# Kernel optimization log

Measured on AMD Instinct MI355X. Metric: run time of the kernel, lower is better.

The kernel has to match this reference:

```python
import math
import jax, jax.numpy as jnp
from jax import lax
import numpy as np

D_MODEL = 1024
BATCH = 8
SEQ = 2048
DEPTH = 2
DEC_BATCH = 32
DEC_SEQ = 4
PAST_LEN = 8192

N_EVEN = (DEPTH + 1) // 2
N_ODD = DEPTH // 2
CONV_CH_A = D_MODEL // 2
CONV_CH_B = D_MODEL // 2
IN_AB = 2 * CONV_CH_A + 3 * CONV_CH_B
KA = 31
KB = 3
KF = 3
HEAD_DIM = 64
N_HEADS = D_MODEL // HEAD_DIM
D_FF = ((8 * D_MODEL // 3 + 255) // 256) * 256
BRANCHES = ((128, 1), (512, 4), (2048, 16))
MAX_WINDOW = 2048
Q_BLOCK = 128
RMS_EPS = 1e-6
LN_EPS = 1e-5


def rms_norm(x, g):
    xf = x.astype(jnp.float32)
    y = xf * lax.rsqrt(jnp.mean(xf * xf, axis=-1, keepdims=True) + RMS_EPS)
    return (y * g.astype(jnp.float32)).astype(x.dtype)


def causal_dwconv(x, state, w):
    k = w.shape[0]
    xp = jnp.concatenate([state.astype(x.dtype), x], axis=1)
    y = lax.conv_general_dilated(xp, w.astype(x.dtype)[:, None, :], (1,), 'VALID',
                                 dimension_numbers=('NWC', 'WIO', 'NWC'),
                                 feature_group_count=x.shape[-1])
    return y, xp[:, xp.shape[1] - (k - 1):]


def conv_mixers(h, st_a, st_b, w_in, wa, ba, lg, lb, wb, w_out):
    z = h @ w_in
    ca, cb = CONV_CH_A, CONV_CH_B
    glu = z[..., :ca] * jax.nn.sigmoid(z[..., ca:2 * ca])
    a, st_a_new = causal_dwconv(glu, st_a, wa)
    af = (a + ba.astype(a.dtype)).astype(jnp.float32)
    mu = jnp.mean(af, axis=-1, keepdims=True)
    var = jnp.mean(jnp.square(af - mu), axis=-1, keepdims=True)
    an = (af - mu) * lax.rsqrt(var + LN_EPS) * lg.astype(jnp.float32) + lb.astype(jnp.float32)
    a_out = (an * jax.nn.sigmoid(an)).astype(h.dtype)
    o = 2 * ca
    gate_b = z[..., o:o + cb]
    gate_c = z[..., o + cb:o + 2 * cb]
    x_t = z[..., o + 2 * cb:o + 3 * cb]
    cbo, st_b_new = causal_dwconv(gate_c * x_t, st_b, wb)
    b_out = gate_b * cbo
    y = jnp.concatenate([a_out, b_out], axis=-1) @ w_out
    return y, st_a_new, st_b_new


def conv_ffn(h, st, w_in, wc, w_down):
    z = h @ w_in
    g, st_new = causal_dwconv(z[..., :D_FF], st, wc)
    return (jax.nn.silu(g) * z[..., D_FF:]) @ w_down, st_new


def alibi_slopes():
    return jnp.asarray(2.0 ** (-8.0 * np.arange(1, N_HEADS + 1) / N_HEADS), dtype=jnp.float32)


def qkv_split(h, w_qkv):
    b, t, _ = h.shape
    z = (h @ w_qkv).reshape(b, t, 3, N_HEADS, HEAD_DIM)
    return z[:, :, 0], z[:, :, 1], z[:, :, 2]


def dilated_branch_prompt(q, k, v, steps, dil, slopes):
    bsz, s_len, nh, hd = q.shape
    sd = s_len // dil
    qb = math.gcd(sd, Q_BLOCK)
    nb = sd // qb
    qf = q.astype(jnp.float32).reshape(bsz, nb, qb, dil, nh, hd)
    pad = ((0, 0), (steps, 0), (0, 0), (0, 0), (0, 0))
    kp = jnp.pad(k.astype(jnp.float32).reshape(bsz, sd, dil, nh, hd), pad)
    vp = jnp.pad(v.astype(jnp.float32).reshape(bsz, sd, dil, nh, hd), pad)
    start = jnp.arange(nb) * qb
    idx = start[:, None] + jnp.arange(qb + steps)[None, :]
    kb = kp[:, idx]
    vb = vp[:, idx]
    s = jnp.einsum('bnirhc,bnjrhc->bnrhij', qf, kb) * (1.0 / math.sqrt(hd))
    ii = jnp.arange(qb)[:, None]
    jj = jnp.arange(qb + steps)[None, :]
    rel = ii + steps - jj
    valid = (rel >= 0) & (rel <= steps) & ((start[:, None, None] + jj - steps) >= 0)[:, :, :]
    bias = -slopes[:, None, None] * (dil * rel).astype(jnp.float32)[None]
    s = jnp.where(valid[None, :, None, None], s + bias, -jnp.inf)
    m = jnp.max(s, axis=-1, keepdims=True)
    p = jnp.exp(s - m)
    l = jnp.sum(p, axis=-1)
    o = jnp.einsum('bnrhij,bnjrhc->bnirhc', p, vb)
    lt = jnp.transpose(l, (0, 1, 4, 2, 3))
    o = (o / lt[..., None]).reshape(bsz, s_len, nh, hd)
    lse = (jnp.transpose(m[..., 0], (0, 1, 4, 2, 3)) + jnp.log(lt)).reshape(bsz, s_len, nh)
    return o, lse


def dilated_branch_sample(q, kc, vc, buf_len, steps, dil, slopes):
    t = q.shape[1]
    hd = q.shape[-1]
    msteps = jnp.arange(steps + 1)
    idx = buf_len + jnp.arange(t)[:, None] - dil * msteps[None, :]
    valid = idx >= 0
    idxc = jnp.maximum(idx, 0)
    kg = kc.astype(jnp.float32)[:, idxc]
    vg = vc.astype(jnp.float32)[:, idxc]
    s = jnp.einsum('bthc,btmhc->bhtm', q.astype(jnp.float32), kg) * (1.0 / math.sqrt(hd))
    s = s - slopes[:, None, None] * (dil * msteps).astype(jnp.float32)[None, None, :]
    s = jnp.where(valid[None, None], s, -jnp.inf)
    m = jnp.max(s, axis=-1, keepdims=True)
    p = jnp.exp(s - m)
    l = jnp.sum(p, axis=-1)
    lt = jnp.transpose(l, (0, 2, 1))
    o = jnp.einsum('bhtm,btmhc->bthc', p, vg) / lt[..., None]
    lse = jnp.transpose(m[..., 0], (0, 2, 1)) + jnp.log(lt)
    return o, lse


def merge_branches(outs, lses):
    w = jax.nn.softmax(jnp.stack(lses, axis=0), axis=0)
    return jnp.sum(w[..., None] * jnp.stack(outs, axis=0), axis=0)


def dilated_attention_prompt(q, k, v, slopes):
    outs, lses = [], []
    for window, dil in BRANCHES:
        o, l = dilated_branch_prompt(q, k, v, window // dil, dil, slopes)
        outs.append(o)
        lses.append(l)
    return merge_branches(outs, lses)


def dilated_attention_sample(q, kc, vc, buf_len, slopes):
    outs, lses = [], []
    for window, dil in BRANCHES:
        o, l = dilated_branch_sample(q, kc, vc, buf_len, window // dil, dil, slopes)
        outs.append(o)
        lses.append(l)
    return merge_branches(outs, lses)


def setup_inputs(seed: int = 0) -> dict:
    key = jax.random.key(seed)
    ks = jax.random.split(key, 24)
    win_len = min(MAX_WINDOW, PAST_LEN)
    f32 = jnp.float32
    nrm = lambda k, shape, scale: jax.random.normal(k, shape, f32) * scale
    return {
        "x_prompt": nrm(ks[0], (BATCH, SEQ, D_MODEL), 1.0),
        "x_sample": nrm(ks[1], (DEC_BATCH, DEC_SEQ, D_MODEL), 1.0),
        "state_conv_a": nrm(ks[2], (N_EVEN, DEC_BATCH, KA - 1, CONV_CH_A), 0.5),
        "state_conv_b": nrm(ks[3], (N_EVEN, DEC_BATCH, KB - 1, CONV_CH_B), 1.0),
        "cache_k": nrm(ks[4], (N_ODD, DEC_BATCH, win_len, N_HEADS, HEAD_DIM), 1.0),
        "cache_v": nrm(ks[5], (N_ODD, DEC_BATCH, win_len, N_HEADS, HEAD_DIM), 1.0),
        "state_ffn": nrm(ks[6], (DEPTH, DEC_BATCH, KF - 1, D_FF), 1.0),
        "g_mix": 1.0 + nrm(ks[7], (DEPTH, D_MODEL), 0.02),
        "g_ffn": 1.0 + nrm(ks[8], (DEPTH, D_MODEL), 0.02),
        "g_final": 1.0 + nrm(ks[9], (D_MODEL,), 0.02),
        "w_in_ab": nrm(ks[10], (N_EVEN, D_MODEL, IN_AB), D_MODEL ** -0.5),
        "conv_a_w": nrm(ks[11], (N_EVEN, KA, CONV_CH_A), KA ** -0.5),
        "conv_a_b": nrm(ks[12], (N_EVEN, CONV_CH_A), 0.02),
        "ln_a_g": 1.0 + nrm(ks[13], (N_EVEN, CONV_CH_A), 0.02),
        "ln_a_b": nrm(ks[14], (N_EVEN, CONV_CH_A), 0.02),
        "conv_b_w": nrm(ks[15], (N_EVEN, KB, CONV_CH_B), KB ** -0.5),
        "w_out_ab": nrm(ks[16], (N_EVEN, CONV_CH_A + CONV_CH_B, D_MODEL), (CONV_CH_A + CONV_CH_B) ** -0.5),
        "w_qkv": nrm(ks[17], (N_ODD, D_MODEL, 3 * N_HEADS * HEAD_DIM), D_MODEL ** -0.5),
        "w_o": nrm(ks[18], (N_ODD, N_HEADS * HEAD_DIM, D_MODEL), (N_HEADS * HEAD_DIM) ** -0.5),
        "w_ffn_in": nrm(ks[19], (DEPTH, D_MODEL, 2 * D_FF), D_MODEL ** -0.5),
        "conv_f_w": nrm(ks[20], (DEPTH, KF, D_FF), KF ** -0.5),
        "w_down": nrm(ks[21], (DEPTH, D_FF, D_MODEL), D_FF ** -0.5),
    }


def reference(x_prompt, x_sample, state_conv_a, state_conv_b, cache_k, cache_v, state_ffn,
              g_mix, g_ffn, g_final, w_in_ab, conv_a_w, conv_a_b, ln_a_g, ln_a_b, conv_b_w, w_out_ab,
              w_qkv, w_o, w_ffn_in, conv_f_w, w_down):
    slopes = alibi_slopes()
    bp, bs = x_prompt.shape[0], x_sample.shape[0]
    buf_len = cache_k.shape[2]
    hp, hs = x_prompt, x_sample
    pa, sa, pb, sb, pk, sk, pv, sv, pf, sf = [], [], [], [], [], [], [], [], [], []
    for layer in range(DEPTH):
        i = layer // 2
        xn_p = rms_norm(hp, g_mix[layer])
        xn_s = rms_norm(hs, g_mix[layer])
        if layer % 2 == 0:
            za = jnp.zeros((bp, KA - 1, CONV_CH_A), hp.dtype)
            zb = jnp.zeros((bp, KB - 1, CONV_CH_B), hp.dtype)
            yp, na, nb_ = conv_mixers(xn_p, za, zb, w_in_ab[i], conv_a_w[i], conv_a_b[i],
                                      ln_a_g[i], ln_a_b[i], conv_b_w[i], w_out_ab[i])
            ys, ma, mb = conv_mixers(xn_s, state_conv_a[i], state_conv_b[i], w_in_ab[i], conv_a_w[i],
                                     conv_a_b[i], ln_a_g[i], ln_a_b[i], conv_b_w[i], w_out_ab[i])
            pa.append(na)
            pb.append(nb_)
            sa.append(ma)
            sb.append(mb)
        else:
            q, k, v = qkv_split(xn_p, w_qkv[i])
            att = dilated_attention_prompt(q, k, v, slopes)
            yp = att.reshape(bp, hp.shape[1], N_HEADS * HEAD_DIM).astype(hp.dtype) @ w_o[i]
            keep = min(MAX_WINDOW, k.shape[1])
            pk.append(k[:, k.shape[1] - keep:])
            pv.append(v[:, v.shape[1] - keep:])
            qs, ks_, vs_ = qkv_split(xn_s, w_qkv[i])
            kc = jnp.concatenate([cache_k[i].astype(ks_.dtype), ks_], axis=1)
            vc = jnp.concatenate([cache_v[i].astype(vs_.dtype), vs_], axis=1)
            att_s = dilated_attention_sample(qs, kc, vc, buf_len, slopes)
            ys = att_s.reshape(bs, hs.shape[1], N_HEADS * HEAD_DIM).astype(hs.dtype) @ w_o[i]
            sk.append(kc[:, kc.shape[1] - buf_len:])
            sv.append(vc[:, vc.shape[1] - buf_len:])
        hp = hp + yp
        hs = hs + ys
        zf = jnp.zeros((bp, KF - 1, D_FF), hp.dtype)
        fp, nfp = conv_ffn(rms_norm(hp, g_ffn[layer]), zf, w_ffn_in[layer], conv_f_w[layer], w_down[layer])
        fs, nfs = conv_ffn(rms_norm(hs, g_ffn[layer]), state_ffn[layer], w_ffn_in[layer], conv_f_w[layer], w_down[layer])
        hp = hp + fp
        hs = hs + fs
        pf.append(nfp)
        sf.append(nfs)
    y_prompt = rms_norm(hp, g_final)
    y_sample = rms_norm(hs, g_final)
    p_conv_a = jnp.stack(pa)
    s_conv_a = jnp.stack(sa)
    p_conv_b = jnp.stack(pb)
    s_conv_b = jnp.stack(sb)
    p_k = jnp.stack(pk)
    s_k = jnp.stack(sk)
    p_v = jnp.stack(pv)
    s_v = jnp.stack(sv)
    p_ffn = jnp.stack(pf)
    s_ffn = jnp.stack(sf)
    return (y_prompt, y_sample, p_conv_a, s_conv_a, p_conv_b, s_conv_b, p_k, s_k, p_v, s_v, p_ffn, s_ffn)
```

## Files before the change

kernel.hip:

```cpp
#include <hip/hip_runtime.h>
#include <hip/hip_cooperative_groups.h>
#include <cstdio>
#include <cstdint>
namespace cg = cooperative_groups;

#define LAS __attribute__((address_space(3)))
typedef unsigned short bf16_t;
typedef short bf16x8 __attribute__((ext_vector_type(8)));
typedef float f32x4 __attribute__((ext_vector_type(4)));
typedef float f32x2 __attribute__((ext_vector_type(2)));
typedef float f32x16 __attribute__((ext_vector_type(16)));
typedef unsigned u32x4 __attribute__((ext_vector_type(4)));
typedef unsigned u32x2 __attribute__((ext_vector_type(2)));
typedef short s16x4 __attribute__((ext_vector_type(4)));

constexpr int D = 1024, SEQ = 2048, NB = 8, MPR = NB * SEQ, NSB = 32, NST = 4, MSA = NSB * NST, MTOT = MPR + MSA, MPAD = 16640;
constexpr int DFF = 2816, NIN = 2560, CH = 512, NH = 16, HD = 64, LBUF = 2048, KA = 31;
constexpr int GAW = 1536;
constexpr float RMS_EPS = 1e-6f, LN_EPS = 1e-5f;
constexpr float LOG2E = 1.4426950408889634f;
constexpr float QSCALE = 0.125f * LOG2E;

constexpr size_t O_YP = 0;
constexpr size_t O_YS = O_YP + (size_t)MPR * D;
// ... 95 lines not shown
__device__ __forceinline__ float row_rstd(const float* ssq, int r, int fq) {
    float s;
    if (r < MPR) { const f32x4 p = *(const f32x4*)(ssq + (size_t)r * 64 + 4 * fq); s = (p.x + p.y) + (p.z + p.w); }
    else { const f32x4* pp = (const f32x4*)(ssq + (size_t)r * 64 + 16 * fq); const f32x4 p = (pp[0] + pp[1]) + (pp[2] + pp[3]); s = (p.x + p.y) + (p.z + p.w); }
    return __builtin_amdgcn_rsqf(fq_sum(s) * (1.0f / D) + RMS_EPS);
}

struct EpiInAB {
    static constexpr bool PERM = true, AFTER_DRAIN = false;
    bf16_t* GA; const float* ssq; float* out;
    __device__ __forceinline__ void operator()(const f32x4 (&acc)[2][2][4][2], const Unit& u, int wr, int wc, int fr, int fq) const {
        const int pn = u.pn, colw = wc * 32 + 8 * fq;
        float rsv[2][4];
#pragma unroll
        for (int ai = 0; ai < 2; ++ai)
#pragma unroll
            for (int m = 0; m < 4; ++m) rsv[ai][m] = row_rstd(ssq, u.pm * BM + ai * HALF + wr * 64 + m * 16 + fr, fq);
        asm volatile("" ::: "memory");
#pragma unroll
        for (int ai = 0; ai < 2; ++ai)
#pragma unroll
            for (int m = 0; m < 4; ++m) {
                const int r = u.pm * BM + ai * HALF + wr * 64 + m * 16 + fr;
                const float rs = rsv[ai][m];
                const f32x4 a0 = acc[ai][0][m][0] * rs, a1 = acc[ai][0][m][1] * rs, g0 = acc[ai][1][m][0] * rs, g1 = acc[ai][1][m][1] * rs;
                bf16_t* rowp = GA + (size_t)r * GAW;
                if (pn < 8) {
                    f32x4 v0, v1;
                    if (pn < 4) {
#pragma unroll
                        for (int i = 0; i < 4; ++i) { v0[i] = a0[i] * sigmoidf_(g0[i]); v1[i] = a1[i] * sigmoidf_(g1[i]); }
                    } else { v0 = a0 * g0; v1 = a1 * g1; }
                    const int cl = 128 * (pn & 3) + colw;
                    u32x4 w; w.x = cvt_pk_bf16(v0[0], v0[1]); w.y = cvt_pk_bf16(v0[2], v0[3]); w.z = cvt_pk_bf16(v1[0], v1[1]); w.w = cvt_pk_bf16(v1[2], v1[3]);
                    *(u32x4*)(rowp + (pn < 4 ? 0 : 512) + cl) = w;
                    const int keep = pn < 4 ? 30 : 2;
                    float* sp = nullptr;
                    if (r < MPR) { const int t = r & (SEQ - 1), b = r >> 11; if (t >= SEQ - keep) sp = out + (pn < 4 ? O_PCA : O_PCB) + ((size_t)(b * keep + (t - (SEQ - keep)))) * CH + cl; }
                    else if (r < MTOT) { const int rs_ = r - MPR, sb = rs_ >> 2, j = rs_ & 3; if (j >= NST - keep || keep == 30) sp = out + (pn < 4 ? O_SCA : O_SCB) + ((size_t)(sb * keep + (keep - NST + j))) * CH + cl; }
                    if (sp) { *(f32x4*)sp = v0; *(f32x4*)(sp + 4) = v1; }
                } else {
                    const int c = 1024 + 256 * (pn - 8) + colw;
                    u32x4 w; w.x = cvt_pk_bf16(a0[0], a0[1]); w.y = cvt_pk_bf16(a0[2], a0[3]); w.z = cvt_pk_bf16(a1[0], a1[1]); w.w = cvt_pk_bf16(a1[2], a1[3]);
                    *(u32x4*)(rowp + c) = w;
                    w.x = cvt_pk_bf16(g0[0], g0[1]); w.y = cvt_pk_bf16(g0[2], g0[3]); w.z = cvt_pk_bf16(g1[0], g1[1]); w.w = cvt_pk_bf16(g1[2], g1[3]);
                    *(u32x4*)(rowp + c + 128) = w;
                }
            }
    }
};
struct EpiResid {
    static constexpr bool PERM = true, AFTER_DRAIN = false;
    bf16_t* HB; float* ssq; int skip;
    __device__ __forceinline__ void operator()(const f32x4 (&acc)[2][2][4][2], const Unit& u, int wr, int wc, int fr, int fq) const {
        const int col0 = u.pn * BM + wc * 32 + 8 * fq;
        if (skip) { if (acc[0][0][0][0][0] == 1.2345e-30f) ssq[0] = 0.f; return; }
#pragma unroll
        for (int ai = 0; ai < 2; ++ai) {
            u32x4 bs[4][2];
#pragma unroll
            for (int m = 0; m < 4; ++m) { const int r = u.pm * BM + ai * HALF + wr * 64 + m * 16 + fr; const int rc = r < MTOT ? r : MTOT - 1;
#pragma unroll
                for (int bj = 0; bj < 2; ++bj) bs[m][bj] = *(const u32x4*)(HB + (size_t)rc * D + col0 + bj * HALF); }
            asm volatile("" ::: "memory");
#pragma unroll
            for (int m = 0; m < 4; ++m) {
                const int r = u.pm * BM + ai * HALF + wr * 64 + m * 16 + fr;
                float s = 0.f;
                if (r < MTOT) {
#pragma unroll
                    for (int bj = 0; bj < 2; ++bj) {
                        const u32x4 b = bs[m][bj];
                        const f32x4 v0 = (f32x4){bflo(b.x), bfhi(b.x), bflo(b.y), bfhi(b.y)} + acc[ai][bj][m][0];
                        const f32x4 v1 = (f32x4){bflo(b.z), bfhi(b.z), bflo(b.w), bfhi(b.w)} + acc[ai][bj][m][1];
                        s += ((v0[0] * v0[0] + v0[1] * v0[1]) + (v0[2] * v0[2] + v0[3] * v0[3])) + ((v1[0] * v1[0] + v1[1] * v1[1]) + (v1[2] * v1[2] + v1[3] * v1[3]));
                        u32x4 w; w.x = cvt_pk_bf16(v0[0], v0[1]); w.y = cvt_pk_bf16(v0[2], v0[3]); w.z = cvt_pk_bf16(v1[0], v1[1]); w.w = cvt_pk_bf16(v1[2], v1[3]);
                        *(u32x4*)(HB + (size_t)r * D + col0 + bj * HALF) = w;
                    }
                }
                s = fq_sum(s);
                if (fq == 0 && r < MTOT) ssq[(size_t)r * 64 + u.pn * 4 + wc] = s;
            }
        }
    }
};
template <int CTRL> __device__ __forceinline__ float dpp_f(float old, float src) {
    return __uint_as_float(__builtin_amdgcn_update_dpp(__float_as_uint(old), __float_as_uint(src), CTRL, 0xf, 0xf, false)); }
struct EpiFfn {
    static constexpr bool PERM = true, AFTER_DRAIN = false;
    LAS unsigned char* lds; bf16_t* U; float* SG; float* SU; const float* wcv; const float* ssq; float* out; const float* fst; int layer;
    __device__ __forceinline__ void operator()(const f32x4 (&acc)[2][2][4][2], const Unit& u, int wr, int wc, int fr, int fq) const {
        asm volatile("" : "+v"(fr), "+v"(fq));
        const int col = u.pn * 128 + wc * 32 + 8 * fq;
        f32x4 w0[2], w1[2], w2[2];
#pragma unroll
        for (int n = 0; n < 2; ++n) { w0[n] = *(const f32x4*)(wcv + col + 4 * n); w1[n] = *(const f32x4*)(wcv + DFF + col + 4 * n); w2[n] = *(const f32x4*)(wcv + 2 * DFF + col + 4 * n); }
        if (u.pm >= MPR / BM) {
#pragma unroll
            for (int ai = 0; ai < 2; ++ai)
#pragma unroll
                for (int m = 0; m < 4; ++m) {
                    const int r = u.pm * BM + ai * HALF + wr * 64 + m * 16 + fr;
                    if (ai * HALF + wr * 64 + m * 16 >= MSA) continue;
                    const float rs = row_rstd(ssq, r, fq);
                    const int rs_ = r - MPR, sb = rs_ >> 2, j = rs_ & 3;
                    const float* sp0 = fst + ((size_t)((layer * NSB + sb) * 2)) * DFF + col;
                    f32x4 g[2], up[2], s0[2], s1[2], o[2];
#pragma unroll
                    for (int n = 0; n < 2; ++n) { g[n] = acc[ai][0][m][n] * rs; up[n] = acc[ai][1][m][n] * rs; s0[n] = *(const f32x4*)(sp0 + 4 * n); s1[n] = *(const f32x4*)(sp0 + DFF + 4 * n); }
#pragma unroll
                    for (int n = 0; n < 2; ++n)
#pragma unroll
                        for (int i = 0; i < 4; ++i) {
                            const float q1 = dpp_f<0x90>(0.f, g[n][i]), q2 = dpp_f<0x40>(0.f, g[n][i]);
                            const float gm1 = (j == 0) ? s1[n][i] : q1, gm2 = (j == 0) ? s0[n][i] : (j == 1) ? s1[n][i] : q2;
                            const float y = w0[n][i] * gm2 + w1[n][i] * gm1 + w2[n][i] * g[n][i];
                            o[n][i] = y * sigmoidf_(y) * up[n][i];
                        }
                    u32x4 w; w.x = cvt_pk_bf16(o[0][0], o[0][1]); w.y = cvt_pk_bf16(o[0][2], o[0][3]); w.z = cvt_pk_bf16(o[1][0], o[1][1]); w.w = cvt_pk_bf16(o[1][2], o[1][3]);
                    *(u32x4*)(U + (size_t)r * DFF + col) = w;
                    if (j >= 2) { float* sp = out + O_SF + ((size_t)((layer * NSB + sb) * 2 + (j - 2))) * DFF + col; *(f32x4*)sp = g[0]; *(f32x4*)(sp + 4) = g[1]; }
                }
            return;
        }
        float rsv[2][4];
#pragma unroll
        for (int ai = 0; ai < 2; ++ai)
#pragma unroll
            for (int m = 0; m < 4; ++m) rsv[ai][m] = row_rstd(ssq, (u.pm * 4 + ai * 2 + wr) * 64 + m * 16 + fr, fq);
        asm volatile("" ::: "memory");
        LAS float* xg = (LAS float*)(lds + STAGE_BYTES);
#pragma unroll
        for (int ai = 0; ai < 2; ++ai) { const int bl = ai * 2 + wr;
            if (bl < 3 && fr >= 14) { LAS float* xp = xg + (bl * 2 + (fr - 14)) * 128 + wc * 32 + 8 * fq; *(LAS f32x4*)xp = acc[ai][0][3][0] * rsv[ai][3]; *(LAS f32x4*)(xp + 4) = acc[ai][0][3][1] * rsv[ai][3]; } }
        asm volatile("s_waitcnt lgkmcnt(0)" ::: "memory");
        __builtin_amdgcn_s_barrier();
#pragma unroll
        for (int ai = 0; ai < 2; ++ai) {
            const int bl = ai * 2 + wr, blk = u.pm * 4 + bl;
            f32x4 gp[2];
            gp[0] = (f32x4){0.f, 0.f, 0.f, 0.f}; gp[1] = gp[0];
            if (bl >= 1 && fr >= 14) { const LAS float* xp = xg + ((bl - 1) * 2 + (fr - 14)) * 128 + wc * 32 + 8 * fq; gp[0] = *(const LAS f32x4*)xp; gp[1] = *(const LAS f32x4*)(xp + 4); }
#pragma unroll
            for (int m = 0; m < 4; ++m) {
                const int r = blk * 64 + m * 16 + fr;
                const float rs = rsv[ai][m];
                f32x4 g[2], up[2], o[2];
#pragma unroll
                for (int n = 0; n < 2; ++n) { g[n] = acc[ai][0][m][n] * rs; up[n] = acc[ai][1][m][n] * rs; }
#pragma unroll
                for (int n = 0; n < 2; ++n)
#pragma unroll
                    for (int i = 0; i < 4; ++i) {
                        const float x1 = dpp_f<0x121>(0.f, gp[n][i]), gm1 = dpp_f<0x111>(x1, g[n][i]);
                        const float x2 = dpp_f<0x122>(0.f, gp[n][i]), gm2 = dpp_f<0x112>(x2, g[n][i]);
                        const float y = w0[n][i] * gm2 + w1[n][i] * gm1 + w2[n][i] * g[n][i];
                        o[n][i] = y * sigmoidf_(y) * up[n][i];
                    }
                const bool seam_lo = (bl == 0) && (m == 0) && (fr < 2), seam_hi = (bl == 3) && (m == 3) && (fr >= 14);
                if (!seam_lo) { u32x4 w; w.x = cvt_pk_bf16(o[0][0], o[0][1]); w.y = cvt_pk_bf16(o[0][2], o[0][3]); w.z = cvt_pk_bf16(o[1][0], o[1][1]); w.w = cvt_pk_bf16(o[1][2], o[1][3]);
                    *(u32x4*)(U + (size_t)r * DFF + col) = w; }
                else { float* sg = SG + ((size_t)u.pm * 4 + fr) * DFF + col; *(f32x4*)sg = g[0]; *(f32x4*)(sg + 4) = g[1];
                       float* su = SU + ((size_t)u.pm * 2 + fr) * DFF + col; *(f32x4*)su = up[0]; *(f32x4*)(su + 4) = up[1]; }
                if (seam_hi) { float* sg = SG + ((size_t)u.pm * 4 + 2 + (fr - 14)) * DFF + col; *(f32x4*)sg = g[0]; *(f32x4*)(sg + 4) = g[1];
                    const int t = r & (SEQ - 1), b = r >> 11;
                    if (t >= SEQ - 2) { float* sp = out + O_PF + ((size_t)((layer * NB + b) * 2 + (t - (SEQ - 2)))) * DFF + col; *(f32x4*)sp = g[0]; *(f32x4*)(sp + 4) = g[1]; } }
// ... 743 lines not shown
            for (int k0 = 0; k0 < 387; k0 += 64) {
                f32x4 kr4[16];
#pragma unroll
                for (int u = 0; u < 16; ++u) { const int kk = k0 + 4 * u + kg; const int kc_ = kk < 387 ? kk : 386;
                    const int g = kc_ / 129, mm = kc_ % 129, dil = (g == 0) ? 1 : (g == 1 ? 4 : 16); const int idx = LBUF + j - mm * dil;
                    const float* kr = (idx >= LBUF) ? kn + (size_t)(idx - LBUF) * D : kc + (size_t)idx * D;
                    kr4[u] = __builtin_nontemporal_load((const f32x4*)(kr + 4 * dc)); }
#pragma unroll
                for (int u = 0; u < 16; ++u) { const int kk = k0 + 4 * u + kg; const int kc_ = kk < 387 ? kk : 386;
                    const int g = kc_ / 129, mm = kc_ % 129, dil = (g == 0) ? 1 : (g == 1 ? 4 : 16);
                    float t = (q4.x * kr4[u].x + q4.y * kr4[u].y) + (q4.z * kr4[u].z + q4.w * kr4[u].w);
                    t += dppmov<0xB1>(t); t += dppmov<0x4E>(t); t += dppmov<0x141>(t); t += dppmov<0x140>(t);
                    const float sc = (kk < 387) ? t - slope2 * (float)(mm * dil) : -INFINITY;
                    if (dc == 0) psc[kk] = sc;
                    mx = fmaxf(mx, sc); }
            }
            mx = wave_max(mx);
            asm volatile("s_waitcnt lgkmcnt(0)" ::: "memory");
            float l = 0.f;
#pragma clang loop unroll(disable)
            for (int rd = 0; rd < 7; ++rd) { const float p = __builtin_amdgcn_exp2f(psc[rd * 64 + lane] - mx); l += p; psc[rd * 64 + lane] = p; }
            l = wave_sum(l);
            asm volatile("s_waitcnt lgkmcnt(0)" ::: "memory");
            f32x4 acc4 = (f32x4){0.f, 0.f, 0.f, 0.f};
#pragma clang loop unroll(disable)
            for (int k0 = 0; k0 < 387; k0 += 64) {
                f32x4 vr4[16]; float pk[16];
#pragma unroll
                for (int u = 0; u < 16; ++u) { const int kk = k0 + 4 * u + kg; const int kc_ = kk < 387 ? kk : 386;
                    const int g = kc_ / 129, mm = kc_ % 129, dil = (g == 0) ? 1 : (g == 1 ? 4 : 16); const int idx = LBUF + j - mm * dil;
                    const float* vr = (idx >= LBUF) ? vn + (size_t)(idx - LBUF) * D : vc + (size_t)idx * D;
                    vr4[u] = __builtin_nontemporal_load((const f32x4*)(vr + 4 * dc)); pk[u] = kk < 387 ? psc[kc_] : 0.f; }
#pragma unroll
                for (int u = 0; u < 16; ++u) acc4 += vr4[u] * pk[u];
            }
#pragma unroll
            for (int e = 0; e < 4; ++e) { acc4[e] += __shfl_xor(acc4[e], 16); acc4[e] += __shfl_xor(acc4[e], 32); }
            const float il = __builtin_amdgcn_rcpf(l);
            if (lane < 16) { u32x2 w; w.x = cvt_pk_bf16(acc4[0] * il, acc4[1] * il); w.y = cvt_pk_bf16(acc4[2] * il, acc4[3] * il);
                *(u32x2*)(O + (size_t)(MPR + sb * NST + j) * D + h * HD + 4 * dc) = w; }
            asm volatile("s_waitcnt lgkmcnt(0)" ::: "memory");
        }
    }
    __syncthreads();
    if (mode & 2) {
    const int nun = NB * NH * 8, per_round = gridDim.x;
    for (int u0 = blockIdx.x; u0 < nun; u0 += per_round) {
        int u = u0;
        if ((gridDim.x & 7) == 0 && nun % (int)gridDim.x == 0) { const int x = blockIdx.x & 7, slot = blockIdx.x >> 3, spx = gridDim.x >> 3, rnd = u0 / per_round, j = rnd * spx + slot; u = x * (nun >> 3) + j;
            const int sq = u & 7, r4 = rnd & 3, qb = (r4 == 0) ? sq : (r4 == 1) ? 7 - sq : (r4 == 2) ? ((sq + 4) & 7) : ((3 - sq) & 7); u = (u & ~7) | qb; }
        const int qblk = u & 7, h = (u >> 3) & 15, b = u >> 7;
        const float slope2 = exp2f(-0.5f * (float)(h + 1)) * LOG2E;
        const bf16_t* Qh = Q + (size_t)b * SEQ * D + h * HD; const bf16_t* Kh = K + (size_t)b * SEQ * D + h * HD; const bf16_t* Vh = V + (size_t)b * SEQ * D + h * HD;
        {
            AttnRes RA, RB;
            attn_task2(Qh, Kh, Vh, slope2, 1, 0, 256 * qblk + 32 * wave, 32, 4, wave & 3, 64 * qblk + 32 * (wave >> 2), 32, lds, wave, lane, RA, RB);
            attn_merge(RA, 32, 32 * wave, 1, true, lds, lane);
            __syncthreads();
            attn_merge(RB, 32, (wave & 3) + 128 * (wave >> 2), 4, false, lds, lane);
            __syncthreads();
            AttnRes3 R3A, R3B;
            attn_task3(Qh, Kh, Vh, slope2, 2 * wave, 2 * wave + 1, 16 * qblk, lds, wave, lane, R3A, R3B);
            attn_merge3(R3A, 2 * wave, lds, lane);
            attn_merge3(R3B, 2 * wave + 1, lds, lane);
            __syncthreads();
        }
        {
            const int ql = tid >> 1, dh = (tid & 1) * 32, hb = (tid & 1) * 8, g4 = at_swz(ql);
            const LAS f32x4* oa = (const LAS f32x4*)(lds + AT_OACC) + ql * 16;
            const float inv = __builtin_amdgcn_rcpf(((const LAS float*)(lds + AT_ML))[ql * 2 + 1]);
            bf16_t* op = O + (size_t)(b * SEQ + 256 * qblk + ql) * D + h * HD + dh;
            f32x4 x[8];
#pragma unroll
            for (int e = 0; e < 8; ++e) x[e] = oa[(hb + e) ^ g4];
#pragma unroll
            for (int e = 0; e < 4; ++e) { const f32x4 x0 = x[2 * e] * inv, x1 = x[2 * e + 1] * inv; u32x4 w; w.x = cvt_pk_bf16(x0[0], x0[1]); w.y = cvt_pk_bf16(x0[2], x0[3]);
                w.z = cvt_pk_bf16(x1[0], x1[1]); w.w = cvt_pk_bf16(x1[2], x1[3]); *(u32x4*)(op + 8 * e) = w; }
        }
        __syncthreads();
    }
    }
}

__device__ __forceinline__ void p13_final(const Args& a, int gw, int NGW, int lane) {
    const bf16_t* HBp = (const bf16_t*)(a.ws + WS_HB); const float* g = a.in[9];
    f32x4 gv[4];
#pragma unroll
    for (int j = 0; j < 4; ++j) gv[j] = ((const f32x4*)g)[64 * j + lane];
    for (int r0 = gw; r0 < MTOT; r0 += 2 * NGW) {
        f32x4 v[2][4];
#pragma unroll
        for (int h = 0; h < 2; ++h) { const int r = r0 + h * NGW; const int rc = r < MTOT ? r : r0; const u32x2* xr = (const u32x2*)(HBp + (size_t)rc * D) + lane;
#pragma unroll
            for (int j = 0; j < 4; ++j) { const u32x2 b = xr[64 * j]; v[h][j] = (f32x4){bflo(b.x), bfhi(b.x), bflo(b.y), bfhi(b.y)}; } }
#pragma unroll
        for (int h = 0; h < 2; ++h) { const int r = r0 + h * NGW; if (r >= MTOT) continue; float s = 0.f;
#pragma unroll
            for (int j = 0; j < 4; ++j) s += (v[h][j].x * v[h][j].x + v[h][j].y * v[h][j].y) + (v[h][j].z * v[h][j].z + v[h][j].w * v[h][j].w);
            const float rstd = rsqrtf(wave_sum(s) * (1.0f / D) + RMS_EPS);
            f32x4* o = (f32x4*)(a.out + (size_t)r * D) + lane;
#pragma unroll
            for (int j = 0; j < 4; ++j) __builtin_nontemporal_store(v[h][j] * rstd * gv[j], o + 64 * j); }
    }
}

__device__ __forceinline__ void sample_gemm_qkv(LAS unsigned char* lds, const bf16_t* A, const bf16_t* Bt, const float* ssq, bf16_t* QKV, float* QS, float* out, int tid, int lane, int wave) {
    constexpr int K = D, KPW = K / 32 / 8, NCB = 3, nitems = (3 * D / 16 / NCB) * 4;
    LAS f32x4* red = (LAS f32x4*)lds;
    for (int it = blockIdx.x; it < nitems; it += gridDim.x) {
        const int cg = it >> 2, rq = it & 3;
        const bf16_t* ap = A + (size_t)(32 * rq + (lane & 15)) * K + wave * KPW * 32 + 8 * (lane >> 4);
        const bf16_t* bp = Bt + (size_t)(16 * NCB * cg + (lane & 15)) * K + wave * KPW * 32 + 8 * (lane >> 4);
        bf16x8 bw[NCB][KPW], a0[KPW], a1[KPW];
#pragma unroll
        for (int ks = 0; ks < KPW; ++ks) { a0[ks] = *(const bf16x8*)(ap + ks * 32); a1[ks] = *(const bf16x8*)(ap + (size_t)16 * K + ks * 32);
#pragma unroll
            for (int cb = 0; cb < NCB; ++cb) bw[cb][ks] = *(const bf16x8*)(bp + (size_t)cb * 16 * K + ks * 32); }
#pragma unroll
        for (int cb = 0; cb < NCB; ++cb) { f32x4 acc0 = (f32x4){0.f, 0.f, 0.f, 0.f}, acc1 = acc0;
#pragma unroll
            for (int ks = 0; ks < KPW; ++ks) { acc0 = __builtin_amdgcn_mfma_f32_16x16x32_bf16(bw[cb][ks], a0[ks], acc0, 0, 0, 0); acc1 = __builtin_amdgcn_mfma_f32_16x16x32_bf16(bw[cb][ks], a1[ks], acc1, 0, 0, 0); }
            red[((cb * 8 + wave) * 2 + 0) * 64 + lane] = acc0; red[((cb * 8 + wave) * 2 + 1) * 64 + lane] = acc1; }
        __syncthreads();
        if (tid < 128 * NCB) {
            const int cb = tid >> 7, rb = (tid >> 6) & 1, ln = tid & 63;
            f32x4 v = red[((cb * 8) * 2 + rb) * 64 + ln];
#pragma unroll
            for (int w = 1; w < 8; ++w) v += red[((cb * 8 + w) * 2 + rb) * 64 + ln];
            const int rs = 32 * rq + 16 * rb + (ln & 15), fq = ln >> 4;
            const int cbk = NCB * cg + cb, c = 16 * cbk + 4 * fq;
            const int which = cbk >> 6, c1 = c - which * D;
            const float rstd = pg8::row_rstd(ssq, MPR + rs, fq) * (which == 0 ? QSCALE : 1.0f);
            const f32x4 o = v * rstd;
            u32x2 w2; w2.x = cvt_pk_bf16(o[0], o[1]); w2.y = cvt_pk_bf16(o[2], o[3]);
            *(u32x2*)(QKV + (size_t)which * ((WS_K - WS_Q) / 2) + (size_t)(MPR + rs) * D + c1) = w2;
            float* fp = (which == 0) ? QS + (size_t)rs * D + c1 : out + (which == 1 ? O_SK : O_SV) + ((size_t)(rs >> 2) * LBUF + (LBUF - NST) + (rs & 3)) * D + c1;
            *(f32x4*)fp = o;
        }
        __syncthreads();
    }
}
template <int MODE, int K>
__device__ __forceinline__ void sample_gemm(LAS unsigned char* lds, const bf16_t* A, const bf16_t* Bt, int N, const float* base, float* Hs, bf16_t* HBs, float* ssq,
                                            bf16_t* QKV, float* QS, float* out, int tid, int lane, int wave) {
    constexpr int KPW = K / 32 / 8;
    const int nitems = (N / 16) * 4;
    LAS f32x4* red = (LAS f32x4*)lds;
    for (int it = blockIdx.x; it < nitems; it += gridDim.x) {
        const int cbk = it >> 2, rq = it & 3;
        const bf16_t* bp = Bt + (size_t)(16 * cbk + (lane & 15)) * K + wave * KPW * 32 + 8 * (lane >> 4);
        const bf16_t* ap = A + (size_t)(32 * rq + (lane & 15)) * K + wave * KPW * 32 + 8 * (lane >> 4);
        bf16x8 bw[KPW], a0[KPW], a1[KPW];
#pragma unroll
        for (int ks = 0; ks < KPW; ++ks) { bw[ks] = *(const bf16x8*)(bp + ks * 32); a0[ks] = *(const bf16x8*)(ap + ks * 32); a1[ks] = *(const bf16x8*)(ap + (size_t)16 * K + ks * 32); }
        f32x4 acc0 = (f32x4){0.f, 0.f, 0.f, 0.f}, acc1 = acc0;
#pragma unroll
        for (int ks = 0; ks < KPW; ++ks) { acc0 = __builtin_amdgcn_mfma_f32_16x16x32_bf16(bw[ks], a0[ks], acc0, 0, 0, 0); acc1 = __builtin_amdgcn_mfma_f32_16x16x32_bf16(bw[ks], a1[ks], acc1, 0, 0, 0); }
        red[(wave * 2 + 0) * 64 + lane] = acc0; red[(wave * 2 + 1) * 64 + lane] = acc1;
        __syncthreads();
        if (tid < 128) {
            const int rb = tid >> 6, ln = tid & 63;
            f32x4 v = red[rb * 64 + ln];
#pragma unroll
            for (int w = 1; w < 8; ++w) v += red[(w * 2 + rb) * 64 + ln];
            const int rs = 32 * rq + 16 * rb + (ln & 15), fq = ln >> 4;
            const int c = 16 * cbk + 4 * fq;
            if (MODE == 0) {
                const u32x2 b2 = *(const u32x2*)(HBs + (size_t)rs * D + c);
                const f32x4 h = (f32x4){bflo(b2.x), bfhi(b2.x), bflo(b2.y), bfhi(b2.y)} + v;
                u32x2 w2; w2.x = cvt_pk_bf16(h[0], h[1]); w2.y = cvt_pk_bf16(h[2], h[3]); *(u32x2*)(HBs + (size_t)rs * D + c) = w2;
                float q = (h[0] * h[0] + h[1] * h[1]) + (h[2] * h[2] + h[3] * h[3]);
                q += __shfl_xor(q, 16); q += __shfl_xor(q, 32);
// ... 102 lines not shown
#define REP_P1 1
#define REP_P2 1
#define REP_P3 1
#define REP_P4 1
#define REP_P6 1
#define PROBE_SKIP_EPI 0
#define REP_P7 1
#define REP_P8 1
#define REP_P8S 1
#define REP_P13 1
#define REPEAT(n) for (int rep_ = 0; rep_ < (n); ++rep_)

    for (int rep_all = 0; rep_all < REP_ALL; ++rep_all) {
    if (rep_all) { GRID_BAR(); }
    REPEAT(REP_P0) { PH(0) { PHASE_BEGIN p0_prologue(a, lds, gw, NGW, lane, wave); } if (rep_ + 1 < REP_P0) { GRID_BAR(); } }
    GRID_BAR();
    REPEAT(REP_P1) { if (rep_) { GRID_BAR(); } PH(1) {
        PHASE_BEGIN
        const int ge = (G == 256) ? GE_P1 : G;
        if ((int)blockIdx.x < ge) {
        pg8::Gemm g{(const bf16_t*)(ws + WS_HB), (const bf16_t*)(ws + WS_WIN), MPAD, NIN, D, wave}; pg8::StaticOrder S; S.init(MPAD, NIN, ge, (int)blockIdx.x);
        pg8::EpiInAB E{(bf16_t*)(ws + WS_GA), (const float*)(ws + WS_SSQ), a.out};
        pg8::gemm_phase<pg8::EpiInAB, pg8::StaticOrder, true, true>(lds, g, S, E);
        } else { p0_weights(a, lds, WI_IN, WI_TOT, ((int)blockIdx.x - ge) * NWAVES + wave, (G - ge) * NWAVES, lane_id(), wave); copy_range<256 - GE_P1>(a, CP_C0, CP_C1, (int)blockIdx.x - ge, wave); }
        if (ge == G && rep_ == 0) copy_range_simple(a, CP_C0, CP_C1, blockIdx.x, G, wave * 64 + lane_id());
    } }
    GRID_BAR();
    REPEAT(REP_P2) { if (rep_) { GRID_BAR(); } PH(2) { PHASE_BEGIN p2_conv(a, lds, tid, lane, wave);
        if (G == 256 && (int)blockIdx.x >= 32 && rep_ == 0) copy_range<224>(a, CP_P2, CP_C0, (int)blockIdx.x - 32, wave);
    } }
    GRID_BAR();
    REPEAT(REP_P3) { if (rep_) { GRID_BAR(); } PH(3) {
        PHASE_BEGIN
        pg8::Gemm g{(const bf16_t*)(ws + WS_AB), (const bf16_t*)(ws + WS_WOUT), MPR, D, D, wave}; pg8::StaticOrder S; S.init(MPR, D, G, (int)blockIdx.x);
        pg8::EpiResid E{(bf16_t*)(ws + WS_HB), (float*)(ws + WS_SSQ), 0};
        pg8::gemm_phase<pg8::EpiResid, pg8::StaticOrder, true, true>(lds, g, S, E);
        sample_gemm<0, D>(lds, (const bf16_t*)(ws + WS_AB) + (size_t)MPR * D, (const bf16_t*)(ws + WS_WOUT), D, nullptr, nullptr, (bf16_t*)(ws + WS_HB) + (size_t)MPR * D,
                          (float*)(ws + WS_SSQ), nullptr, nullptr, nullptr, tid, lane, wave);
    } }
    GRID_BAR();
#pragma clang loop unroll(disable)
    for (int layer = 0; layer < 2; ++layer) {
        if (layer == 1) {
            REPEAT(REP_P7) { if (rep_) { GRID_BAR(); } PH(7) {
                PHASE_BEGIN
                pg8::Gemm g{(const bf16_t*)(ws + WS_HB), (const bf16_t*)(ws + WS_WQKV), MPR, 3 * D, D, wave}; pg8::StaticOrder S; S.init(MPR, 3 * D, G, (int)blockIdx.x);
                pg8::EpiQkv E{(bf16_t*)(ws + WS_Q), (float*)(ws + WS_QS), (const float*)(ws + WS_SSQ), a.out};
                pg8::gemm_phase<pg8::EpiQkv, pg8::StaticOrder, true, true>(lds, g, S, E);
                sample_gemm_qkv(lds, (const bf16_t*)(ws + WS_HB) + (size_t)MPR * D, (const bf16_t*)(ws + WS_WQKV), (const float*)(ws + WS_SSQ), (bf16_t*)(ws + WS_Q), (float*)(ws + WS_QS), a.out,
                                wave * 64 + lane_id(), lane_id(), wave);
            } }
            GRID_BAR();
            REPEAT(REP_P8) { if (rep_) { GRID_BAR(); } PH(8) { PHASE_BEGIN p8_attention(a, lds, tid, lane, wave, 2); } }
            REPEAT(REP_P8S) { PH(8) { PHASE_BEGIN p8_attention(a, lds, tid, lane, wave, 1); } }
            GRID_BAR();
            PH(9) {
                PHASE_BEGIN
                pg8::Gemm g{(const bf16_t*)(ws + WS_AB), (const bf16_t*)(ws + WS_WO), MPR, D, D, wave}; pg8::StaticOrder S; S.init(MPR, D, G, (int)blockIdx.x);
                pg8::EpiResid E{(bf16_t*)(ws + WS_HB), (float*)(ws + WS_SSQ), 0};
                pg8::gemm_phase<pg8::EpiResid, pg8::StaticOrder, true, true>(lds, g, S, E);
                sample_gemm<0, D>(lds, (const bf16_t*)(ws + WS_AB) + (size_t)MPR * D, (const bf16_t*)(ws + WS_WO), D, nullptr, nullptr, (bf16_t*)(ws + WS_HB) + (size_t)MPR * D,
                                  (float*)(ws + WS_SSQ), nullptr, nullptr, nullptr, tid, lane, wave);
            }
            GRID_BAR();
        }
        REPEAT(REP_P4) { if (rep_) { GRID_BAR(); } PH(4) {
            PHASE_BEGIN
            const int ge = (G == 256) ? GE_FF : G;
            const size_t clo = layer ? CP_C2 : CP_C1, chi = layer ? CP_TOT : CP_C2;
            if ((int)blockIdx.x >= ge) { if (rep_ == 0) copy_range<256 - GE_FF>(a, clo, chi, (int)blockIdx.x - ge, wave); } else {
            pg8::Gemm g{(const bf16_t*)(ws + WS_HB), (const bf16_t*)(ws + (layer ? WS_WF1 : WS_WF0)), MPAD, 2 * DFF, D, wave}; pg8::StaticOrder S; S.init(MPAD, 2 * DFF, ge, (int)blockIdx.x);
            pg8::EpiFfn E{lds, (bf16_t*)(ws + WS_U), (float*)(ws + WS_SG), (float*)(ws + WS_SU), a.in[20] + (size_t)layer * 3 * DFF, (const float*)(ws + WS_SSQ), a.out, a.in[6], layer};
            pg8::gemm_phase<pg8::EpiFfn, pg8::StaticOrder, true, true>(lds, g, S, E);
            }
            if (ge == G && rep_ == 0) copy_range_simple(a, clo, chi, blockIdx.x, G, wave * 64 + lane_id());
        } }
        GRID_BAR();
        REPEAT(REP_P6) { if (rep_) { GRID_BAR(); } PH(6) {
            PHASE_BEGIN
            pg8::Gemm g{(const bf16_t*)(ws + WS_U), (const bf16_t*)(ws + (layer ? WS_WD1 : WS_WD0)), MPR, D, DFF, wave}; pg8::StaticOrder S; S.init(MPR, D, G, (int)blockIdx.x);
            { pg8::Unit u_; for (int i = 0; S.next(i, u_); ++i) panel_fix(a, layer, u_.pm, tid); }
            asm volatile("s_waitcnt vmcnt(0)" ::: "memory"); __syncthreads();
            const bool real_ = (rep_ + 1 == REP_P6);
            pg8::EpiResid E{(bf16_t*)(ws + WS_HB), real_ ? (float*)(ws + WS_SSQ) : (float*)(ws + WS_ZU), real_ ? 0 : 1};
            pg8::gemm_phase<pg8::EpiResid, pg8::StaticOrder, true, true>(lds, g, S, E);
            if (real_) sample_gemm<0, DFF>(lds, (const bf16_t*)(ws + WS_U) + (size_t)MPR * DFF, (const bf16_t*)(ws + (layer ? WS_WD1 : WS_WD0)), D, nullptr, nullptr, (bf16_t*)(ws + WS_HB) + (size_t)MPR * D,
                                (float*)(ws + WS_SSQ), nullptr, nullptr, nullptr, tid, lane, wave);
        } }
        GRID_BAR();
    }
    REPEAT(REP_P13) { if (rep_) { GRID_BAR(); } PH(13) { PHASE_BEGIN p13_final(a, gw, NGW, lane); } }
    }
}

extern "C" void kernel_launch(void* const* d_in, const int* in_sizes, int n_in, void* d_out, int out_size, void* d_ws, size_t ws_size, hipStream_t stream) {
    static int grid = 0;
    if (grid == 0) {
        if (n_in != 22 || (size_t)out_size != O_END || ws_size < WS_END) { fprintf(stderr, "kernel_launch: unexpected shapes (n_in %d, out %d, ws %zu, need %zu)\n", n_in, out_size, ws_size, (size_t)WS_END); grid = -1; return; }
        int dev = 0, cus = 0, per_cu = 0;
        if (hipGetDevice(&dev) != hipSuccess || hipDeviceGetAttribute(&cus, hipDeviceAttributeMultiprocessorCount, dev) != hipSuccess) { grid = -1; return; }
        if (hipFuncSetAttribute((const void*)mega_fwd, hipFuncAttributeMaxDynamicSharedMemorySize, LDS_BYTES) != hipSuccess) { fprintf(stderr, "kernel_launch: hipFuncSetAttribute failed\n"); grid = -1; return; }
        if (hipOccupancyMaxActiveBlocksPerMultiprocessor(&per_cu, (const void*)mega_fwd, NTHREADS, LDS_BYTES) != hipSuccess || per_cu < 1) { fprintf(stderr, "kernel_launch: occupancy query failed (%d)\n", per_cu); (void)hipGetLastError(); grid = -1; return; }
        grid = cus * 1;
    }
    if (grid < 0) return;
    if (hipMemsetAsync((char*)d_ws + WS_CTL, 0, CTL_BYTES, stream) != hipSuccess) { fprintf(stderr, "kernel_launch: memset failed\n"); return; }
    Args a{};
    for (int i = 0; i < 22; ++i) a.in[i] = (const float*)d_in[i];
    a.out = (float*)d_out; a.ws = (unsigned char*)d_ws;
    void* args[] = {&a};
    hipError_t e = hipLaunchCooperativeKernel((const void*)mega_fwd, dim3(grid), dim3(NTHREADS), args, LDS_BYTES, stream);
    if (e != hipSuccess) fprintf(stderr, "cooperative launch failed: %s (grid %d)\n", hipGetErrorString(e), grid);
}
```

Before: 1.280 ms.

## Fuse final RMSNorm into last down-projection epilogue with cross-tile row sync

In the last layer's down-projection GEMM, the epilogue now adds the residual, publishes per-tile partial sums of squares, spins on a per-row-panel counter until all four column tiles have contributed, and then writes the final RMSNorm output directly in fp32. The separate final-norm phase now only processes the sample rows. This removes a re-read of the residual stream and the final phase's pass over prompt rows. In exchange it adds an intra-phase spin-wait between blocks that assumes all four column tiles of a panel are co-resident, and relies on counters in the control region being zeroed.

```diff
diff --git a/kernel.hip b/kernel.hip
--- a/kernel.hip
+++ b/kernel.hip
@@ -201,6 +201,64 @@
                 if (fq == 0 && r < MTOT) ssq[(size_t)r * 64 + u.pn * 4 + wc] = s;
             }
         }
+    }
+};
+constexpr int PANEL_CNT = 8192;
+struct EpiFinal {
+    static constexpr bool PERM = true, AFTER_DRAIN = false;
+    const bf16_t* HB; float* ssq; const float* gain; float* out; unsigned* ctl;
+    __device__ __forceinline__ void operator()(const f32x4 (&acc_)[2][2][4][2], const Unit& u, int wr, int wc, int fr, int fq) const {
+        f32x4 (&h)[2][2][4][2] = const_cast<f32x4 (&)[2][2][4][2]>(acc_);
+        const int col0 = u.pn * BM + wc * 32 + 8 * fq;
+#pragma unroll
+        for (int ai = 0; ai < 2; ++ai) {
+            u32x4 bs[4][2];
+#pragma unroll
+            for (int m = 0; m < 4; ++m) { const int r = u.pm * BM + ai * HALF + wr * 64 + m * 16 + fr;
+#pragma unroll
+                for (int bj = 0; bj < 2; ++bj) bs[m][bj] = *(const u32x4*)(HB + (size_t)r * D + col0 + bj * HALF); }
+#pragma unroll
+            for (int m = 0; m < 4; ++m) {
+                const int r = u.pm * BM + ai * HALF + wr * 64 + m * 16 + fr;
+                float s = 0.f;
+#pragma unroll
+                for (int bj = 0; bj < 2; ++bj) {
+                    const u32x4 b = bs[m][bj];
+                    const f32x4 v0 = (f32x4){bflo(b.x), bfhi(b.x), bflo(b.y), bfhi(b.y)} + h[ai][bj][m][0];
+                    const f32x4 v1 = (f32x4){bflo(b.z), bfhi(b.z), bflo(b.w), bfhi(b.w)} + h[ai][bj][m][1];
+                    s += ((v0[0] * v0[0] + v0[1] * v0[1]) + (v0[2] * v0[2] + v0[3] * v0[3])) + ((v1[0] * v1[0] + v1[1] * v1[1]) + (v1[2] * v1[2] + v1[3] * v1[3]));
+                    h[ai][bj][m][0] = v0; h[ai][bj][m][1] = v1;
+                }
+                s = fq_sum(s);
+                if (fq == 0) __hip_atomic_store(&ssq[(size_t)r * 64 + u.pn * 4 + wc], s, __ATOMIC_RELAXED, __HIP_MEMORY_SCOPE_AGENT);
+            }
+        }
+        asm volatile("s_waitcnt vmcnt(0)" ::: "memory");
+        __builtin_amdgcn_s_barrier();
+        if (wr == 0 && wc == 0 && fr == 0 && fq == 0) {
+            unsigned* cnt = ctl + PANEL_CNT + 64 * u.pm;
+            (void)__hip_atomic_fetch_add(cnt, 1u, __ATOMIC_RELAXED, __HIP_MEMORY_SCOPE_AGENT);
+            unsigned sp = 0;
+            while (__hip_atomic_load(cnt, __ATOMIC_RELAXED, __HIP_MEMORY_SCOPE_AGENT) < 4u) { __builtin_amdgcn_s_sleep(2); if (++sp > (1u << 20)) break; }
+        }
+        __builtin_amdgcn_s_barrier();
+        f32x4 gv[2][2];
+#pragma unroll
+        for (int bj = 0; bj < 2; ++bj) { gv[bj][0] = *(const f32x4*)(gain + col0 + bj * HALF); gv[bj][1] = *(const f32x4*)(gain + col0 + bj * HALF + 4); }
+#pragma unroll
+        for (int ai = 0; ai < 2; ++ai)
+#pragma unroll
+            for (int m = 0; m < 4; ++m) {
+                const int r = u.pm * BM + ai * HALF + wr * 64 + m * 16 + fr;
+                float rs;
+                { const float* pp = ssq + (size_t)r * 64 + 4 * fq; float sq = 0.f;
+#pragma unroll
+                  for (int e = 0; e < 4; ++e) sq += __hip_atomic_load(pp + e, __ATOMIC_RELAXED, __HIP_MEMORY_SCOPE_AGENT);
+                  rs = __builtin_amdgcn_rsqf(fq_sum(sq) * (1.0f / D) + RMS_EPS); }
+                float* yp = out + (size_t)r * D + col0;
+#pragma unroll
+                for (int bj = 0; bj < 2; ++bj) { __builtin_nontemporal_store(h[ai][bj][m][0] * rs * gv[bj][0], (f32x4*)(yp + bj * HALF)); __builtin_nontemporal_store(h[ai][bj][m][1] * rs * gv[bj][1], (f32x4*)(yp + bj * HALF + 4)); }
+            }
     }
 };
 template <int CTRL> __device__ __forceinline__ float dpp_f(float old, float src) {
@@ -1110,12 +1168,12 @@
     }
 }
 
-__device__ __forceinline__ void p13_final(const Args& a, int gw, int NGW, int lane) {
+__device__ __forceinline__ void p13_final(const Args& a, int row_lo, int gw, int NGW, int lane) {
     const bf16_t* HBp = (const bf16_t*)(a.ws + WS_HB); const float* g = a.in[9];
     f32x4 gv[4];
 #pragma unroll
     for (int j = 0; j < 4; ++j) gv[j] = ((const f32x4*)g)[64 * j + lane];
-    for (int r0 = gw; r0 < MTOT; r0 += 2 * NGW) {
+    for (int r0 = row_lo + gw; r0 < MTOT; r0 += 2 * NGW) {
         f32x4 v[2][4];
 #pragma unroll
         for (int h = 0; h < 2; ++h) { const int r = r0 + h * NGW; const int rc = r < MTOT ? r : r0; const u32x2* xr = (const u32x2*)(HBp + (size_t)rc * D) + lane;
@@ -1384,14 +1442,19 @@
             { pg8::Unit u_; for (int i = 0; S.next(i, u_); ++i) panel_fix(a, layer, u_.pm, tid); }
             asm volatile("s_waitcnt vmcnt(0)" ::: "memory"); __syncthreads();
             const bool real_ = (rep_ + 1 == REP_P6);
+            if (layer == 1 && G == 256 && REP_P6 == 1) {
+                pg8::EpiFinal E{(const bf16_t*)(ws + WS_HB), (float*)(ws + WS_SSQ), a.in[9], a.out + O_YP, (unsigned*)ws};
+                pg8::gemm_phase<pg8::EpiFinal, pg8::StaticOrder, true, true>(lds, g, S, E);
+            } else {
             pg8::EpiResid E{(bf16_t*)(ws + WS_HB), real_ ? (float*)(ws + WS_SSQ) : (float*)(ws + WS_ZU), real_ ? 0 : 1};
             pg8::gemm_phase<pg8::EpiResid, pg8::StaticOrder, true, true>(lds, g, S, E);
+            }
             if (real_) sample_gemm<0, DFF>(lds, (const bf16_t*)(ws + WS_U) + (size_t)MPR * DFF, (const bf16_t*)(ws + (layer ? WS_WD1 : WS_WD0)), D, nullptr, nullptr, (bf16_t*)(ws + WS_HB) + (size_t)MPR * D,
                                 (float*)(ws + WS_SSQ), nullptr, nullptr, nullptr, tid, lane, wave);
         } }
         GRID_BAR();
     }
-    REPEAT(REP_P13) { if (rep_) { GRID_BAR(); } PH(13) { PHASE_BEGIN p13_final(a, gw, NGW, lane); } }
+    REPEAT(REP_P13) { if (rep_) { GRID_BAR(); } PH(13) { PHASE_BEGIN p13_final(a, (G == 256 && REP_P6 == 1) ? MPR : 0, gw, NGW, lane); } }
     }
 }
 
```

Measured after the change: 1.269 ms. Within noise of the previous version (-0.9%).
